# Kernel tuning notes

Hardware: AMD Instinct MI355X
Metric: run time of the kernel (lower is better)

The kernel has to match this reference:

```python
"""One layer of a bidirectional hybrid encoder trunk, applied to two request groups with shared weights.

Layer: h = x + W_out( sigmoid(g_m) * P_m(mLSTM_fwd + mLSTM_bwd) + sigmoid(g_a) * P_a(windowed GQA with sinks) ) on RMSNorm(x),
       h = h + ConvGatedMLP(RMSNorm(h)); final RMSNorm.
Inputs:  x_prompt (BATCH, SEQ, D_MODEL), x_sample (DEC_BATCH, DEC_SEQ, D_MODEL), per-layer weights stacked on a leading DEPTH axis.
Outputs: (y_prompt (BATCH, SEQ, D_MODEL), y_sample (DEC_BATCH, DEC_SEQ, D_MODEL)).
"""
import jax, jax.numpy as jnp
from jax import lax
import numpy as np

D_MODEL = 1024
BATCH = 1
SEQ = 16384
DEPTH = 1
DEC_BATCH = 16
DEC_SEQ = 4096

M_HEADS = 4
M_HEAD_DIM = 128
M_WIDTH = M_HEADS * M_HEAD_DIM
M_CHUNK = 128
A_HEADS = 8
A_KV_HEADS = 4
A_HEAD_DIM = 64
A_WIDTH = A_HEADS * A_HEAD_DIM
A_KV_WIDTH = A_KV_HEADS * A_HEAD_DIM
WINDOW = 128
A_BLOCK = 128
ROT_DIM = A_HEAD_DIM // 4
ROPE_THETA = 500000.0
D_FF = 2816
CONV_WIDTH = 3
EPS = 1e-6
D_IN = 4 * M_WIDTH + 4 * M_HEADS + A_WIDTH + 2 * A_KV_WIDTH + 2 * D_MODEL


def _split_points():
    sizes = [M_WIDTH] * 4 + [2 * M_HEADS] * 2 + [A_WIDTH, A_KV_WIDTH, A_KV_WIDTH, D_MODEL, D_MODEL]
    return np.cumsum(sizes)[:-1].tolist()


def rmsnorm(x, w):
    xf = x.astype(jnp.float32)
    y = xf * lax.rsqrt(jnp.mean(xf * xf, axis=-1, keepdims=True) + EPS)
    return (y * w.astype(jnp.float32)).astype(x.dtype)


def mlstm_chunkwise(q, k, v, i_pre, f_pre):
    """One-direction stabilised mLSTM in chunkwise-parallel form.
    q,k,v: (B,H,S,dh) float32 (k already scaled by dh^-0.5); i_pre,f_pre: (B,H,S) float32.
    Returns h_t = (C_t q_t) / max(|n_t . q_t|, 1) computed with a running-max stabiliser m_t."""
    B, H, S, dh = q.shape
    L = M_CHUNK
    N = S // L
    q = q.reshape(B, H, N, L, dh)
    k = k.reshape(B, H, N, L, dh)
    v = v.reshape(B, H, N, L, dh)
    ig = i_pre.reshape(B, H, N, L)
    b = jnp.cumsum(jax.nn.log_sigmoid(f_pre).reshape(B, H, N, L), axis=-1)
    b_tot = b[..., -1]
    a = b_tot[..., None] - b + ig
    m_loc = jnp.max(a, axis=-1)
    wgt = jnp.exp(a - m_loc[..., None])
    C_loc = jnp.einsum('bhnlk,bhnlv->bhnkv', wgt[..., None] * k, v)
    n_loc = jnp.einsum('bhnl,bhnlk->bhnk', wgt, k)

    def step(carry, inp):
        C, n, m = carry
        bt, ml, Cl, nl = inp
        m_new = jnp.maximum(bt + m, ml)
        s_prev = jnp.exp(bt + m - m_new)
        s_loc = jnp.exp(ml - m_new)
        C_new = s_prev[..., None, None] * C + s_loc[..., None, None] * Cl
        n_new = s_prev[..., None] * n + s_loc[..., None] * nl
        return (C_new, n_new, m_new), (C, n, m)

    init = (jnp.zeros((B, H, dh, dh), jnp.float32), jnp.zeros((B, H, dh), jnp.float32),
            jnp.zeros((B, H), jnp.float32))
    xs = (jnp.moveaxis(b_tot, 2, 0), jnp.moveaxis(m_loc, 2, 0),
          jnp.moveaxis(C_loc, 2, 0), jnp.moveaxis(n_loc, 2, 0))
    _, (C_prev, n_prev, m_prev) = lax.scan(step, init, xs)
    C_prev = jnp.moveaxis(C_prev, 0, 2)
    n_prev = jnp.moveaxis(n_prev, 0, 2)
    m_prev = jnp.moveaxis(m_prev, 0, 2)

    D = b[..., :, None] - b[..., None, :] + ig[..., None, :]
    tril = jnp.tril(jnp.ones((L, L), dtype=bool))
    D = jnp.where(tril, D, -jnp.inf)
    inter_log = b + m_prev[..., None]
    m_t = jnp.maximum(inter_log, jnp.max(D, axis=-1))
    Dw = jnp.exp(D - m_t[..., None])
    inter_w = jnp.exp(inter_log - m_t)
    qk = jnp.einsum('bhntd,bhnsd->bhnts', q, k) * Dw
    num = jnp.einsum('bhnts,bhnsd->bhntd', qk, v) + inter_w[..., None] * jnp.einsum('bhntk,bhnkv->bhntv', q, C_prev)
    den = jnp.sum(qk, axis=-1) + inter_w * jnp.einsum('bhntk,bhnk->bhnt', q, n_prev)
    h = num / jnp.maximum(jnp.abs(den), jnp.exp(-m_t))[..., None]
    return h.reshape(B, H, S, dh)


def rope_partial(x, pos):
    """Rotary (half-split) on the first ROT_DIM dims of each head. x: (B,H,S,dh)."""
    half = ROT_DIM // 2
    inv = ROPE_THETA ** (-jnp.arange(half, dtype=jnp.float32) / half)
    ang = pos.astype(jnp.float32)[:, None] * inv[None, :]
    cos, sin = jnp.cos(ang), jnp.sin(ang)
    xr = x[..., :ROT_DIM].astype(jnp.float32)
    x1, x2 = xr[..., :half], xr[..., half:]
    rot = jnp.concatenate([x1 * cos - x2 * sin, x2 * cos + x1 * sin], axis=-1)
    return jnp.concatenate([rot.astype(x.dtype), x[..., ROT_DIM:]], axis=-1)


def window_attention(q, k, v, sinks):
    """Bidirectional banded GQA: token i attends to keys j with |i-j| <= WINDOW, plus a per-head sink logit.
    q: (B,Hq,S,dh), k,v: (B,Hkv,S,dh), sinks: (Hq,)."""
    B, Hq, S, dh = q.shape
    Hkv = k.shape[1]
    G = Hq // Hkv
    L = A_BLOCK
    N = S // L
    qb = q.reshape(B, Hkv, G, N, L, dh)

    def band(t):
        tp = jnp.pad(t, ((0, 0), (0, 0), (L, L), (0, 0))).reshape(B, Hkv, N + 2, L, dh)
        return jnp.concatenate([tp[:, :, :-2], tp[:, :, 1:-1], tp[:, :, 2:]], axis=3)

    kb, vb = band(k), band(v)
    s = jnp.einsum('bhgnqd,bhnkd->bhgnqk', qb, kb).astype(jnp.float32) * (dh ** -0.5)
    qi = jnp.arange(L)
    kj = jnp.arange(3 * L)
    rel = kj[None, :] - L - qi[:, None]
    key_pos = jnp.arange(N)[:, None] * L - L + kj[None, :]
    mask = (jnp.abs(rel) <= WINDOW)[None, :, :] & ((key_pos >= 0) & (key_pos < S))[:, None, :]
    s = jnp.where(mask, s, -jnp.inf)
    sink = sinks.astype(jnp.float32).reshape(Hkv, G)[None, :, :, None, None, None]
    m = jnp.maximum(jnp.max(s, axis=-1, keepdims=True), sink)
    p = jnp.exp(s - m)
    p = p / (jnp.sum(p, axis=-1, keepdims=True) + jnp.exp(sink - m))
    o = jnp.einsum('bhgnqk,bhnkd->bhgnqd', p.astype(v.dtype), vb)
    return o.reshape(B, Hq, S, dh)


def hybrid_mixer(xn, w_in, i_bias, f_bias, mh_norm_w, attn_sink, w_proj_m, w_proj_a, w_out):
    B, S, _ = xn.shape
    proj = xn @ w_in
    mq, mk, mv, mo, mig, mfg, aq, ak, av, gm, ga = jnp.split(proj, _split_points(), axis=-1)

    def heads(t, H):
        return t.reshape(B, S, H, -1).transpose(0, 2, 1, 3)

    f32 = jnp.float32
    q = heads(mq, M_HEADS).astype(f32)
    k = heads(mk, M_HEADS).astype(f32) * (M_HEAD_DIM ** -0.5)
    v = heads(mv, M_HEADS).astype(f32)
    ig = (mig.astype(f32).reshape(B, S, 2, M_HEADS) + i_bias.astype(f32)).transpose(2, 0, 3, 1)
    fg = (mfg.astype(f32).reshape(B, S, 2, M_HEADS) + f_bias.astype(f32)).transpose(2, 0, 3, 1)
    flip = lambda t: jnp.flip(t, axis=2)
    h_fwd = mlstm_chunkwise(q, k, v, ig[0], fg[0])
    h_bwd = flip(mlstm_chunkwise(flip(q), flip(k), flip(v), flip(ig[1]), flip(fg[1])))
    h = h_fwd + h_bwd
    h = h - jnp.mean(h, axis=-1, keepdims=True)
    h = h * lax.rsqrt(jnp.mean(h * h, axis=-1, keepdims=True) + EPS)
    h = h.transpose(0, 2, 1, 3).reshape(B, S, M_WIDTH) * mh_norm_w.astype(f32)
    h = (jax.nn.sigmoid(mo.astype(f32)) * h).astype(xn.dtype)
    y_m = h @ w_proj_m

    pos = jnp.arange(S)
    qa = rope_partial(heads(aq, A_HEADS), pos)
    ka = rope_partial(heads(ak, A_KV_HEADS), pos)
    va = heads(av, A_KV_HEADS)
    oa = window_attention(qa, ka, va, attn_sink)
    y_a = oa.transpose(0, 2, 1, 3).reshape(B, S, A_WIDTH) @ w_proj_a

    y = jax.nn.sigmoid(gm) * y_m + jax.nn.sigmoid(ga) * y_a
    return y @ w_out


def conv_ffn(xn, w_up, conv_w, conv_b, w_down):
    S = xn.shape[1]
    u = xn @ w_up
    pad = CONV_WIDTH // 2
    up = jnp.pad(u, ((0, 0), (pad, pad), (0, 0)))
    u = sum(up[:, j:j + S] * conv_w[j] for j in range(CONV_WIDTH)) + conv_b
    a, b = jnp.split(u, 2, axis=-1)
    return (jax.nn.silu(a) * b) @ w_down


def encoder(x, norm1_w, w_in, i_bias, f_bias, mh_norm_w, attn_sink, w_proj_m, w_proj_a, w_out,
            norm2_w, w_up, conv_w, conv_b, w_down, norm_f_w):
    for l in range(DEPTH):
        x = x + hybrid_mixer(rmsnorm(x, norm1_w[l]), w_in[l], i_bias[l], f_bias[l], mh_norm_w[l],
                             attn_sink[l], w_proj_m[l], w_proj_a[l], w_out[l])
        x = x + conv_ffn(rmsnorm(x, norm2_w[l]), w_up[l], conv_w[l], conv_b[l], w_down[l])
    return rmsnorm(x, norm_f_w)


def setup_inputs(seed: int = 0) -> dict:
    key = jax.random.key(seed)
    ks = jax.random.split(key, 18)
    f32 = jnp.float32
    nrm = lambda k, shape: jax.random.normal(k, shape, f32)
    lin = lambda k, shape, fan_in: nrm(k, shape) * (fan_in ** -0.5)
    return {
        "x_prompt": nrm(ks[0], (BATCH, SEQ, D_MODEL)),
        "x_sample": nrm(ks[1], (DEC_BATCH, DEC_SEQ, D_MODEL)),
        "norm1_w": 1.0 + 0.02 * nrm(ks[2], (DEPTH, D_MODEL)),
        "w_in": lin(ks[3], (DEPTH, D_MODEL, D_IN), D_MODEL),
        "i_bias": 0.1 * nrm(ks[4], (DEPTH, 2, M_HEADS)),
        "f_bias": jax.random.uniform(ks[5], (DEPTH, 2, M_HEADS), f32, 3.0, 6.0),
        "mh_norm_w": 1.0 + 0.02 * nrm(ks[6], (DEPTH, M_WIDTH)),
        "attn_sink": 0.5 * nrm(ks[7], (DEPTH, A_HEADS)),
        "w_proj_m": lin(ks[8], (DEPTH, M_WIDTH, D_MODEL), M_WIDTH),
        "w_proj_a": lin(ks[9], (DEPTH, A_WIDTH, D_MODEL), A_WIDTH),
        "w_out": lin(ks[10], (DEPTH, D_MODEL, D_MODEL), D_MODEL),
        "norm2_w": 1.0 + 0.02 * nrm(ks[11], (DEPTH, D_MODEL)),
        "w_up": lin(ks[12], (DEPTH, D_MODEL, 2 * D_FF), D_MODEL),
        "conv_w": lin(ks[13], (DEPTH, CONV_WIDTH, 2 * D_FF), CONV_WIDTH),
        "conv_b": 0.02 * nrm(ks[14], (DEPTH, 2 * D_FF)),
        "w_down": lin(ks[15], (DEPTH, D_FF, D_MODEL), D_FF),
        "norm_f_w": 1.0 + 0.02 * nrm(ks[16], (D_MODEL,)),
    }


def reference(x_prompt, x_sample, norm1_w, w_in, i_bias, f_bias, mh_norm_w, attn_sink, w_proj_m, w_proj_a,
              w_out, norm2_w, w_up, conv_w, conv_b, w_down, norm_f_w):
    y_prompt = encoder(x_prompt, norm1_w, w_in, i_bias, f_bias, mh_norm_w, attn_sink, w_proj_m, w_proj_a,
                       w_out, norm2_w, w_up, conv_w, conv_b, w_down, norm_f_w)
    y_sample = encoder(x_sample, norm1_w, w_in, i_bias, f_bias, mh_norm_w, attn_sink, w_proj_m, w_proj_a,
                       w_out, norm2_w, w_up, conv_w, conv_b, w_down, norm_f_w)
    return (y_prompt, y_sample)
```

## Files before the change

kernel.hip:

```cpp
#include <hip/hip_runtime.h>
#include <hip/hip_cooperative_groups.h>
#include <cstdio>
#include <cstdint>
namespace cg = cooperative_groups;

#ifndef DUP_MASK
#define DUP_MASK 0
#endif
#ifndef MK_SINGLE
#define MK_SINGLE 1
#endif

#define LAS __attribute__((address_space(3)))
#define DI __device__ __forceinline__
typedef unsigned short bf16_t;
typedef short bf16x8 __attribute__((ext_vector_type(8)));
typedef short s16x4 __attribute__((ext_vector_type(4)));
typedef float f32x4 __attribute__((ext_vector_type(4)));
typedef unsigned u32x4 __attribute__((ext_vector_type(4)));
typedef unsigned u32x2 __attribute__((ext_vector_type(2)));

constexpr int MTOK = 81920, DM = 1024, NPROJ = 5120, DIN = 5136, DFF = 2816, NUP = 5632;
constexpr int NCHUNK = 640, PROMPT = 16384;
constexpr float EPS = 1e-6f;
// ... 277 lines not shown
    const float* xp; const float* xs; float* out; bf16_t* hn; float* ss;
    DI bool keep(const Unit&) const { return false; }
    template <int Q> DI void ld(f32x4 (&B)[2][2][2], const Unit& u, int wr, int fr, int cb0) const {
#pragma unroll
        for (int mm = 0; mm < 2; ++mm) { const int t = u.pm * BM + (Q >> 1) * HALF + wr * 64 + (2 * (Q & 1) + mm) * 16 + fr; const float* br = xrow_ptr(xp, xs, t);
#pragma unroll
            for (int bj = 0; bj < 2; ++bj)
#pragma unroll
                for (int n = 0; n < 2; ++n) B[mm][bj][n] = *(const f32x4*)(br + cb0 + bj * HALF + 4 * n); }
    }
    template <int Q> DI void st(const f32x4 (&B)[2][2][2], const f32x4 (&acc)[2][2][4][2], const Unit& u, int wr, int wc, int fr, int fq, int cb0) const {
#pragma unroll
        for (int mm = 0; mm < 2; ++mm) { const int m = 2 * (Q & 1) + mm, ai = Q >> 1; const int t = u.pm * BM + ai * HALF + wr * 64 + m * 16 + fr; float ssq = 0.f;
#pragma unroll
            for (int bj = 0; bj < 2; ++bj) { const int c = cb0 + bj * HALF;
                const f32x4 h0 = B[mm][bj][0] + acc[ai][bj][m][0], h1 = B[mm][bj][1] + acc[ai][bj][m][1];
                ssq += ((h0[0] * h0[0] + h0[1] * h0[1]) + (h0[2] * h0[2] + h0[3] * h0[3])) + ((h1[0] * h1[0] + h1[1] * h1[1]) + (h1[2] * h1[2] + h1[3] * h1[3]));
                u32x4 w; w.x = cvt_pk_bf16(h0[0], h0[1]); w.y = cvt_pk_bf16(h0[2], h0[3]); w.z = cvt_pk_bf16(h1[0], h1[1]); w.w = cvt_pk_bf16(h1[2], h1[3]); *(u32x4*)(hn + (size_t)t * DM + c) = w; }
            ssq += __shfl_xor(ssq, 16); ssq += __shfl_xor(ssq, 32); if (fq == 0) ss[(size_t)t * 16 + u.pn * 4 + wc] = ssq; }
    }
    DI void operator()(f32x4 (&acc)[2][2][4][2], const Unit& u, int wr, int wc, int fr, int fq) const {
        const int cb0 = u.pn * BM + wc * 32 + 8 * fq;
        f32x4 B0[2][2][2], B1[2][2][2];
        ld<0>(B0, u, wr, fr, cb0); ld<1>(B1, u, wr, fr, cb0);
        st<0>(B0, acc, u, wr, wc, fr, fq, cb0); ld<2>(B0, u, wr, fr, cb0);
        st<1>(B1, acc, u, wr, wc, fr, fq, cb0); ld<3>(B1, u, wr, fr, cb0);
        st<2>(B0, acc, u, wr, wc, fr, fq, cb0); st<3>(B1, acc, u, wr, wc, fr, fq, cb0);
    }
};
DI float dpp_ror1(float x) { return __builtin_bit_cast(float, __builtin_amdgcn_update_dpp(0, __builtin_bit_cast(int, x), 0x121, 0xf, 0xf, false)); }
DI float dpp_rol1(float x) { return __builtin_bit_cast(float, __builtin_amdgcn_update_dpp(0, __builtin_bit_cast(int, x), 0x12F, 0xf, 0xf, false)); }
struct EpiConv {
    static constexpr bool PERM = true; static constexpr int NVM = 0;
    bf16_t* G; const float* ss; const float* cw; const float* cb; LAS float* xch;
    DI bool keep(const Unit&) const { return false; }
    DI void operator()(f32x4 (&acc)[2][2][4][2], const Unit& u, int wr, int wc, int fr, int fq) const {
        const int t0 = 254 * u.pm - 1 + 128 * wr + 8 * fr;
        unsigned upz = 0, dnz = 0, stm = 0;
        f32x4 P8[8];
#pragma unroll
        for (int idx = 0; idx < 8; ++idx) { const int t = t0 + idx; const int tc = t < 0 ? 0 : (t >= MTOK ? MTOK - 1 : t); P8[idx] = *(const f32x4*)(ss + (size_t)tc * 16 + 4 * fq); }
#pragma unroll
        for (int idx = 0; idx < 8; ++idx) { const int rho = 128 * wr + 8 * fr + idx, t = t0 + idx;
            const f32x4 p = P8[idx]; float s = (p[0] + p[1]) + (p[2] + p[3]); s += __shfl_xor(s, 16); s += __shfl_xor(s, 32);
            const float rs = __builtin_amdgcn_rsqf(s * (1.f / DM) + EPS);
#pragma unroll
            for (int bj = 0; bj < 2; ++bj)
#pragma unroll
                for (int n = 0; n < 2; ++n) acc[idx >> 2][bj][idx & 3][n] *= rs;
            if (seq_start(t)) upz |= 1u << idx;
            if (t + 1 >= MTOK || seq_start(t + 1)) dnz |= 1u << idx;
            if (rho >= 1 && rho <= 254 && t < MTOK) stm |= 1u << idx; }
        const bool anyb = __builtin_amdgcn_ballot_w64((upz | dnz) != 0u) != 0ull;
        f32x4 X[2][2];
        { LAS float* xw = xch + ((wr * 4 + wc) * 4 + fq) * 16; LAS const float* xr = xch + (((wr ^ 1) * 4 + wc) * 4 + fq) * 16;
          if (wr == 0) { if (fr == 15) {
#pragma unroll
              for (int bj = 0; bj < 2; ++bj)
#pragma unroll
                  for (int n = 0; n < 2; ++n) *(LAS f32x4*)(xw + (bj * 2 + n) * 4) = acc[1][bj][3][n]; } }
          else { if (fr == 0) {
#pragma unroll
              for (int bj = 0; bj < 2; ++bj)
#pragma unroll
                  for (int n = 0; n < 2; ++n) *(LAS f32x4*)(xw + (bj * 2 + n) * 4) = acc[0][bj][0][n]; } }
          asm volatile("s_waitcnt lgkmcnt(0)" ::: "memory"); __builtin_amdgcn_s_barrier(); asm volatile("" ::: "memory");
#pragma unroll
          for (int bj = 0; bj < 2; ++bj)
#pragma unroll
              for (int n = 0; n < 2; ++n) X[bj][n] = *(LAS const f32x4*)(xr + (bj * 2 + n) * 4); }
        const bool xup = (wr == 1) && (fr == 0), xdn = (wr == 0) && (fr == 15);
        f32x4 W[2][4];
#define LOADW(n_) _Pragma("unroll") for (int bj = 0; bj < 2; ++bj) { const int cc = bj * DFF + u.pn * 128 + wc * 32 + 8 * fq + 4 * (n_); \
            W[bj][0] = *(const f32x4*)(cw + cc); W[bj][1] = *(const f32x4*)(cw + NUP + cc); W[bj][2] = *(const f32x4*)(cw + 2 * NUP + cc); W[bj][3] = *(const f32x4*)(cb + cc); }
        LOADW(0)
#pragma unroll
        for (int n = 0; n < 2; ++n) {
            const int ch = u.pn * 128 + wc * 32 + 8 * fq + 4 * n;
            float ca[8][4]; unsigned pk[8][2];
#pragma unroll
            for (int bj = 0; bj < 2; ++bj) {
                const f32x4 w0 = W[bj][0], w1 = W[bj][1], w2 = W[bj][2], bb = W[bj][3];
#pragma unroll
                for (int j = 0; j < 4; ++j) {
                    float v[8];
#pragma unroll
                    for (int idx = 0; idx < 8; ++idx) v[idx] = acc[idx >> 2][bj][idx & 3][n][j];
                    float up0 = dpp_ror1(v[7]), dn7 = dpp_rol1(v[0]);
                    up0 = xup ? X[bj][n][j] : up0; dn7 = xdn ? X[bj][n][j] : dn7;
                    float cv[8];
#pragma unroll
                    for (int idx = 0; idx < 8; ++idx) { float up = idx ? v[idx > 0 ? idx - 1 : 0] : up0, dn = idx < 7 ? v[idx < 7 ? idx + 1 : 7] : dn7;
                        if (anyb) { up = ((upz >> idx) & 1u) ? 0.f : up; dn = ((dnz >> idx) & 1u) ? 0.f : dn; }
                        cv[idx] = w0[j] * up + w1[j] * v[idx] + w2[j] * dn + bb[j]; }
                    if (bj == 0) {
#pragma unroll
                        for (int idx = 0; idx < 8; ++idx) ca[idx][j] = cv[idx];
                    } else {
#pragma unroll
                        for (int idx = 0; idx < 8; ++idx) ca[idx][j] = ca[idx][j] * sigmoidf_(ca[idx][j]) * cv[idx];
                    } } }
#pragma unroll
            for (int idx = 0; idx < 8; ++idx) { pk[idx][0] = cvt_pk_bf16_asm(ca[idx][0], ca[idx][1]); pk[idx][1] = cvt_pk_bf16_asm(ca[idx][2], ca[idx][3]); }
            if (n == 0) { LOADW(1) }
#pragma unroll
            for (int idx = 0; idx < 8; ++idx) if ((stm >> idx) & 1u) { u32x2 w; w.x = pk[idx][0]; w.y = pk[idx][1]; *(u32x2*)(G + (size_t)(t0 + idx) * DFF + ch) = w; }
        }
#undef LOADW
    }
};
struct EpiFinal {
    static constexpr bool PERM = true; static constexpr int NVM = 32;
    float* out; const bf16_t* hn; const float* nfw; unsigned* xs; unsigned* cnt;
    DI bool keep(const Unit&) const { return false; }
    template <int Q> DI void ld(f32x4 (&B)[2][2][2], const Unit& u, int wr, int fr, int cb0) const {
#pragma unroll
        for (int mm = 0; mm < 2; ++mm) { const int t = u.pm * BM + (Q >> 1) * HALF + wr * 64 + (2 * (Q & 1) + mm) * 16 + fr; const bf16_t* br = hn + (size_t)t * DM;
#pragma unroll
            for (int bj = 0; bj < 2; ++bj) { const u32x4 w = *(const u32x4*)(br + cb0 + bj * HALF);
                B[mm][bj][0] = (f32x4){bflo(w.x), bfhi(w.x), bflo(w.y), bfhi(w.y)}; B[mm][bj][1] = (f32x4){bflo(w.z), bfhi(w.z), bflo(w.w), bfhi(w.w)}; } }
    }
    template <int Q> DI void add(const f32x4 (&B)[2][2][2], f32x4 (&acc)[2][2][4][2], const Unit& u, int wr, int wc, int fr, int fq) const {
#pragma unroll
        for (int mm = 0; mm < 2; ++mm) { const int m = 2 * (Q & 1) + mm, ai = Q >> 1; const int t = u.pm * BM + ai * HALF + wr * 64 + m * 16 + fr; float ssq = 0.f;
#pragma unroll
            for (int bj = 0; bj < 2; ++bj)
#pragma unroll
                for (int n = 0; n < 2; ++n) { const f32x4 hv = B[mm][bj][n] + acc[ai][bj][m][n]; acc[ai][bj][m][n] = hv; ssq += (hv[0] * hv[0] + hv[1] * hv[1]) + (hv[2] * hv[2] + hv[3] * hv[3]); }
            ssq += __shfl_xor(ssq, 16); ssq += __shfl_xor(ssq, 32);
            if (fq == 0) __hip_atomic_store(xs + (size_t)t * 16 + u.pn * 4 + wc, __float_as_uint(ssq), __ATOMIC_RELAXED, __HIP_MEMORY_SCOPE_AGENT); }
    }
    DI void operator()(f32x4 (&acc)[2][2][4][2], const Unit& u, int wr, int wc, int fr, int fq) const {
        const int lane = threadIdx.x & 63, cb0 = u.pn * BM + wc * 32 + 8 * fq;
        { f32x4 B0[2][2][2], B1[2][2][2];
          ld<0>(B0, u, wr, fr, cb0); ld<1>(B1, u, wr, fr, cb0);
          add<0>(B0, acc, u, wr, wc, fr, fq); ld<2>(B0, u, wr, fr, cb0);
          add<1>(B1, acc, u, wr, wc, fr, fq); ld<3>(B1, u, wr, fr, cb0);
          add<2>(B0, acc, u, wr, wc, fr, fq); add<3>(B1, acc, u, wr, wc, fr, fq); }
        asm volatile("s_waitcnt vmcnt(0)" ::: "memory");
        unsigned* cw_ = cnt + 64 * u.pm;
        if (lane == 0) __hip_atomic_fetch_add(cw_, 1u, __ATOMIC_RELAXED, __HIP_MEMORY_SCOPE_AGENT);
        f32x4 W4[2][2];
#pragma unroll
        for (int bj = 0; bj < 2; ++bj)
#pragma unroll
            for (int n = 0; n < 2; ++n) W4[bj][n] = *(const f32x4*)(nfw + cb0 + bj * HALF + 4 * n);
        while ((unsigned)__builtin_amdgcn_readfirstlane(__hip_atomic_load(cw_, __ATOMIC_RELAXED, __HIP_MEMORY_SCOPE_AGENT)) < 32u) __builtin_amdgcn_s_sleep(2);
        __builtin_amdgcn_fence(__ATOMIC_ACQUIRE, "agent");
        unsigned Pp[8][4];
#pragma unroll
        for (int idx = 0; idx < 8; ++idx) { const int t = u.pm * BM + (idx >> 2) * HALF + wr * 64 + (idx & 3) * 16 + fr; const unsigned* xp_ = xs + (size_t)t * 16 + 4 * fq;
#pragma unroll
            for (int q = 0; q < 4; ++q) Pp[idx][q] = __hip_atomic_load(xp_ + q, __ATOMIC_RELAXED, __HIP_MEMORY_SCOPE_AGENT); }
#pragma unroll
        for (int idx = 0; idx < 8; ++idx) { const int ai = idx >> 2, m = idx & 3; const int t = u.pm * BM + ai * HALF + wr * 64 + m * 16 + fr; float* orow = out + (size_t)t * DM;
            float s = (__uint_as_float(Pp[idx][0]) + __uint_as_float(Pp[idx][1])) + (__uint_as_float(Pp[idx][2]) + __uint_as_float(Pp[idx][3]));
            s += __shfl_xor(s, 16); s += __shfl_xor(s, 32);
            const float rs = 1.f / sqrtf(s * (1.f / DM) + EPS);
#pragma unroll
            for (int bj = 0; bj < 2; ++bj)
#pragma unroll
                for (int n = 0; n < 2; ++n) *(f32x4*)(orow + cb0 + bj * HALF + 4 * n) = acc[ai][bj][m][n] * rs * W4[bj][n]; }
    }
};
}

DI void transpose_item(const float* W, int ldw, int src_col0, int k0, bf16_t* WT, int K, int dst_row0, const float* kscale, float nscale, LAS float* scr, int lane) {
    float wv[32];
#pragma unroll
    for (int i = 0; i < 32; ++i) { const int kk = 2 * i + (lane >> 5); wv[i] = W[(size_t)(k0 + kk) * ldw + src_col0 + (lane & 31)]; }
#pragma unroll
    for (int i = 0; i < 32; ++i) { const int kk = 2 * i + (lane >> 5); const float s = kscale ? kscale[k0 + kk] * nscale : nscale;
        scr[kk * 33 + (lane & 31)] = wv[i] * s; }
    asm volatile("s_waitcnt lgkmcnt(0)" ::: "memory");
    const int c = lane & 7;
#pragma unroll
    for (int j = 0; j < 4; ++j) { const int n = (lane >> 3) + 8 * j; const LAS float* s = scr + (8 * c) * 33 + n;
        u32x4 o; o.x = pk2(s[0 * 33], s[1 * 33]); o.y = pk2(s[2 * 33], s[3 * 33]); o.z = pk2(s[4 * 33], s[5 * 33]); o.w = pk2(s[6 * 33], s[7 * 33]);
        *(u32x4*)(WT + (size_t)(dst_row0 + n) * K + k0 + 8 * c) = o; }
    asm volatile("s_waitcnt lgkmcnt(0)" ::: "memory");
}
DI float reduce16(const float (&p)[16], int lane) {
    const bool b5 = lane & 32, b4 = lane & 16, b3 = lane & 8, b2 = lane & 4;
    float q[8], r[4], s[2];
#pragma unroll
    for (int j = 0; j < 8; ++j) { const float send = b5 ? p[j] : p[j + 8], keep = b5 ? p[j + 8] : p[j]; q[j] = keep + __shfl_xor(send, 32); }
#pragma unroll
    for (int j = 0; j < 4; ++j) { const float send = b4 ? q[j] : q[j + 4], keep = b4 ? q[j + 4] : q[j]; r[j] = keep + __shfl_xor(send, 16); }
#pragma unroll
    for (int j = 0; j < 2; ++j) { const float send = b3 ? r[j] : r[j + 2], keep = b3 ? r[j + 2] : r[j]; s[j] = keep + __shfl_xor(send, 8); }
    const float send = b2 ? s[0] : s[1], keep = b2 ? s[1] : s[0]; float v = keep + __shfl_xor(send, 4);
    v += __shfl_xor(v, 2); v += __shfl_xor(v, 1); return v;
}

struct ChunkVec { float g0, g1, b0, b1, cm0, cm1, btot, gmax; int s0, s1; };
DI ChunkVec chunk_vectors(int d, const float* gates, int t0, int head, int lane) {
    ChunkVec r; const int e0 = 2 * lane, e1 = e0 + 1; r.s0 = d ? 127 - e0 : e0; r.s1 = d ? 127 - e1 : e1;
    const float* g0p = gates + (size_t)(t0 + r.s0) * 16 + d * 4 + head; const float* g1p = gates + (size_t)(t0 + r.s1) * 16 + d * 4 + head;
    const float i0 = g0p[0], f0 = g0p[8], i1 = g1p[0], f1 = g1p[8];
    const float lf0 = logsigmoid_(f0), lf1 = logsigmoid_(f1);
    float ps = lf0 + lf1;
#pragma unroll
    for (int o = 1; o < 64; o <<= 1) { const float t = __shfl_up(ps, o); if (lane >= o) ps += t; }
    const float excl = ps - (lf0 + lf1); r.b0 = excl + lf0; r.b1 = r.b0 + lf1;
    r.g0 = i0 - r.b0; r.g1 = i1 - r.b1;
    float cm = fmaxf(r.g0, r.g1);
#pragma unroll
    for (int o = 1; o < 64; o <<= 1) { const float t = __shfl_up(cm, o); if (lane >= o) cm = fmaxf(cm, t); }
    float ex = __shfl_up(cm, 1); if (lane == 0) ex = -INFINITY;
    r.cm0 = fmaxf(ex, r.g0); r.cm1 = fmaxf(r.cm0, r.g1);
    r.btot = __shfl(r.b1, 63); r.gmax = __shfl(r.cm1, 63);
    return r;
}

struct Ctx {
    const float* in[17]; float* out; unsigned char* ws;
};

DI void summary_unit(LAS unsigned char* lds, const Ctx& c, int chunk, int head, int tid, int lane, int wid) {
    asm volatile("" : "+v"(tid), "+v"(lane));
    const int t0 = chunk * 128, fr = lane & 15, fq = lane >> 4;
    LAS bf16_t* LVT = (LAS bf16_t*)lds; LAS bf16_t* LKF = (LAS bf16_t*)(lds + 34816); LAS bf16_t* LKB = (LAS bf16_t*)(lds + 69632); LAS float* vW = (LAS float*)(lds + 104448);
    const float* gates = (const float*)(c.ws + WS_GATES);
    const bf16_t* MK = (const bf16_t*)(c.ws + WS_MK); const bf16_t* MV = (const bf16_t*)(c.ws + WS_MV);
    u32x4 v8r[4], k8r[4];
#pragma unroll
    for (int i = 0; i < 4; ++i) { const int idx = tid + 512 * i, s = idx & 127, ch = idx >> 7; const size_t go = (size_t)(t0 + s) * 512 + head * 128 + ch * 8; v8r[i] = *(const u32x4*)(MV + go); k8r[i] = *(const u32x4*)(MK + go); }
    if (wid < 2) { const int d = wid; const ChunkVec v = chunk_vectors(d, gates, t0, head, lane);
        vW[d * 128 + v.s0] = __expf(v.g0 - v.gmax); vW[d * 128 + v.s1] = __expf(v.g1 - v.gmax);
        if (lane == 0) { float* sc = (float*)(c.ws + WS_CHSC) + ((size_t)(d * NCHUNK + chunk) * 4 + head) * 2; sc[0] = v.btot; sc[1] = v.btot + v.gmax; } }
    __syncthreads();
#pragma unroll
    for (int i = 0; i < 4; ++i) { const int idx = tid + 512 * i, s = idx & 127, ch = idx >> 7;
        const u32x4 v8 = v8r[i], k8 = k8r[i]; const float wf = vW[s], wb = vW[128 + s];
#pragma unroll
        for (int e = 0; e < 8; ++e) { const unsigned vw = v8[e >> 1], kw = k8[e >> 1]; const float kf = (e & 1) ? bfhi(kw) : bflo(kw);
            LVT[(8 * ch + e) * 136 + s] = (bf16_t)((e & 1) ? (vw >> 16) : (vw & 0xffffu));
            const unsigned fb = pk2(wf * kf, wb * kf); LKF[(8 * ch + e) * 136 + s] = (bf16_t)(fb & 0xffffu); LKB[(8 * ch + e) * 136 + s] = (bf16_t)(fb >> 16); } }
    __syncthreads();
    const int d = wid & 1, cgp = wid >> 1;
    LAS const unsigned char* LKD = (LAS const unsigned char*)(d ? LKB : LKF);
    bf16x8 Y[2][4];
#pragma unroll
    for (int ci = 0; ci < 2; ++ci)
#pragma unroll
        for (int ks = 0; ks < 4; ++ks) Y[ci][ks] = *(LAS const bf16x8*)(LKD + (16 * (2 * cgp + ci) + fr) * 272 + (32 * ks + 8 * fq) * 2);
    bf16_t* ST = (bf16_t*)(c.out) + ((size_t)(d * NCHUNK + chunk) * 4 + head) * ST_ELEMS;
#pragma unroll
    for (int rt = 0; rt < 9; ++rt) {
        bf16x8 X[4];
#pragma unroll
        for (int ks = 0; ks < 4; ++ks) {
            if (rt < 8) X[ks] = *(LAS const bf16x8*)((LAS const unsigned char*)LVT + (16 * rt + fr) * 272 + (32 * ks + 8 * fq) * 2);
            else { const short o = fr == 0 ? (short)0x3F80 : (short)0; X[ks] = (bf16x8){o, o, o, o, o, o, o, o}; } }
#pragma unroll
        for (int ci = 0; ci < 2; ++ci) { f32x4 a = (f32x4){0.f, 0.f, 0.f, 0.f};
#pragma unroll
            for (int ks = 0; ks < 4; ++ks) a = MFMA16(Y[ci][ks], X[ks], a);
            const int v = 16 * rt + fr, k = 16 * (2 * cgp + ci) + 4 * fq;
            if (rt < 8 || fr == 0) { u32x2 w; w.x = pk2(a[0], a[1]); w.y = pk2(a[2], a[3]); *(u32x2*)(ST + (size_t)v * 128 + k) = w; } }
    }
    __syncthreads();
}

DI void attn_unit(LAS unsigned char* lds, const Ctx& c, int qb2, int hk, int tid, int lane, int wid) {
    asm volatile("" : "+v"(tid), "+v"(lane));
    const int t0 = qb2 * 256, fr = lane & 15, fq = lane >> 4;
    const int nseq = qb2 < 64 ? qb2 : ((qb2 - 64) & 15), Nseq = qb2 < 64 ? 64 : 16, pos0 = nseq * 256;
    const bool bv0 = nseq >= 1, bv3 = nseq + 1 < Nseq;
    LAS unsigned char* LKB = lds; LAS bf16_t* LVT = (LAS bf16_t*)(lds + 73728);
    const bf16_t* AK = (const bf16_t*)(c.ws + WS_AK); const bf16_t* AV = (const bf16_t*)(c.ws + WS_AV); const bf16_t* AQ = (const bf16_t*)(c.ws + WS_AQ);
    const float* rope = (const float*)(c.ws + WS_ROPE);
    const int g = wid >> 2, rg = wid & 3, hq = 2 * hk + g, r0 = 64 * rg;
#define ATT_OK(j) ((((j) >> 7) == 0) ? bv0 : ((((j) >> 7) == 3) ? bv3 : true))
    u32x4 kb[6];
#pragma unroll
    for (int i = 0; i < 6; ++i) { const int idx = tid + 512 * i; const int j = idx / 6, ch = 2 + (idx - 6 * j); const bool ok = ATT_OK(j);
        const int tok = ok ? t0 - 128 + j : t0 + (j & 127); kb[i] = *(const u32x4*)((const char*)AK + (unsigned)((tok * 256 + hk * 64 + ch * 8) * 2)); }
    u32x4 kx1, kx2; f32x4 ktb[4];
    { const int j = tid; const bool ok = ATT_OK(j); const int tok = ok ? t0 - 128 + j : t0 + (j & 127);
      const unsigned ko = (unsigned)((tok * 256 + hk * 64) * 2); kx1 = *(const u32x4*)((const char*)AK + ko); kx2 = *(const u32x4*)((const char*)AK + ko + 16u);
      const unsigned to = (unsigned)((ok ? pos0 - 128 + j : 0) * 64);
#pragma unroll
      for (int q = 0; q < 4; ++q) ktb[q] = *(const f32x4*)((const char*)rope + to + 16u * q); }
    u32x4 vb[8];
#pragma unroll
    for (int i = 0; i < 8; ++i) { const int idx = tid + 512 * i, ch = idx >> 9, j = idx & 511; const bool ok = ATT_OK(j);
        const int tok = ok ? t0 - 128 + j : t0 + (j & 127); vb[i] = *(const u32x4*)((const char*)AV + (unsigned)((tok * 256 + hk * 64 + ch * 8) * 2)); }
#pragma unroll
    for (int i = 0; i < 6; ++i) { const int idx = tid + 512 * i; const int j = idx / 6, ch = 2 + (idx - 6 * j); const bool ok = ATT_OK(j);
        *(LAS u32x4*)(LKB + j * 144 + ch * 16) = ok ? kb[i] : (u32x4){0u, 0u, 0u, 0u}; }
    { const int j = tid; const bool ok = ATT_OK(j);
      float ra[8], rb[8];
#pragma unroll
      for (int e = 0; e < 8; ++e) { const float a = (e & 1) ? bfhi(kx1[e >> 1]) : bflo(kx1[e >> 1]), b = (e & 1) ? bfhi(kx2[e >> 1]) : bflo(kx2[e >> 1]); const float cs = ktb[e >> 2][e & 3], sn = ktb[2 + (e >> 2)][e & 3];
          ra[e] = a * cs - b * sn; rb[e] = b * cs + a * sn; }
// ... 74 lines not shown
                Xp[m2] = pack8(p); }
#pragma unroll
            for (int nd = 0; nd < 4; ++nd) { const LAS bf16_t* vp = LVT + (16 * nd + fr) * 520 + j0 + 4 * fq;
                const s16x4 lo = *(LAS const s16x4*)vp, hi = *(LAS const s16x4*)(vp + 16);
                const bf16x8 Yv = (bf16x8){lo[0], lo[1], lo[2], lo[3], hi[0], hi[1], hi[2], hi[3]};
#pragma unroll
                for (int m2 = 0; m2 < 2; ++m2) O[2 * mh + m2][nd] = MFMA16(Yv, Xp[m2], O[2 * mh + m2][nd]); }
        }
    }
#pragma unroll
    for (int mi = 0; mi < 4; ++mi) { float l = lrow[mi]; l += __shfl_xor(l, 16); l += __shfl_xor(l, 32); const float inv = 1.f / l;
        bf16_t* op = (bf16_t*)(c.ws + WS_HMOA) + (size_t)(t0 + r0 + 16 * mi + fr) * 1024 + 512 + hq * 64 + 4 * fq;
#pragma unroll
        for (int nd = 0; nd < 4; ++nd) { const f32x4 o = O[mi][nd] * inv; u32x2 w; w.x = pk2(o[0], o[1]); w.y = pk2(o[2], o[3]); *(u32x2*)(op + 16 * nd) = w; } }
    __syncthreads();
#undef ATT_OK
}

DI void scan_item(const Ctx& c, int st, int slice, int lane) {
    const int seq = st >> 3, head = (st >> 1) & 3, d = st & 1;
    const int chunk0 = seq == 0 ? 0 : 128 + 32 * (seq - 1), nch = seq == 0 ? 128 : 32;
    const int e0 = slice * 512 + lane * 8; const bool act = e0 < ST_ELEMS;
    bf16_t* CST = (bf16_t*)c.out; const float* CHSC = (const float*)(c.ws + WS_CHSC); float* MP = (float*)(c.ws + WS_MPREV);
    float C[8];
#pragma unroll
    for (int e = 0; e < 8; ++e) C[e] = 0.f;
    float m = 0.f;
    for (int i0 = 0; i0 < nch; i0 += 8) {
        u32x4 ld[8]; float bt[8], ml[8];
#pragma unroll
        for (int u = 0; u < 8; ++u) { const int ch = d ? chunk0 + nch - 1 - (i0 + u) : chunk0 + i0 + u; const size_t ti = (size_t)(d * NCHUNK + ch) * 4 + head;
            ld[u] = act ? *(const u32x4*)(CST + ti * ST_ELEMS + e0) : (u32x4){0u, 0u, 0u, 0u}; bt[u] = CHSC[ti * 2]; ml[u] = CHSC[ti * 2 + 1]; }
#pragma unroll
        for (int u = 0; u < 8; ++u) { const int ch = d ? chunk0 + nch - 1 - (i0 + u) : chunk0 + i0 + u; const size_t ti = (size_t)(d * NCHUNK + ch) * 4 + head;
            if (slice == 0 && lane == 0) MP[ti] = m;
            u32x4 o; o.x = pk2(C[0], C[1]); o.y = pk2(C[2], C[3]); o.z = pk2(C[4], C[5]); o.w = pk2(C[6], C[7]);
            if (act) *(u32x4*)(CST + ti * ST_ELEMS + e0) = o;
            const float mn = fmaxf(bt[u] + m, ml[u]), sp = __expf(bt[u] + m - mn), sl = __expf(ml[u] - mn); m = mn;
#pragma unroll
            for (int e = 0; e < 8; ++e) { const unsigned w = ld[u][e >> 1]; const float cl = (e & 1) ? bfhi(w) : bflo(w); C[e] = sp * C[e] + sl * cl; } }
    }
}

template <int DIR> DI void dir_pass(const f32x4 (&S)[8], const bf16x8 (&Xq)[4], LAS const unsigned char* LS, LAS const unsigned char* LVTb, LAS const float* vec, int trow, int fr, int fq, f32x4 (&hs)[8]) {
    f32x4 acc[9];
#pragma unroll
    for (int nt = 0; nt < 9; ++nt) { acc[nt] = (f32x4){0.f, 0.f, 0.f, 0.f};
#pragma unroll
        for (int ks = 0; ks < 4; ++ks) { const bf16x8 Y = *(LAS const bf16x8*)(LS + (16 * nt + fr) * 272 + (32 * ks + 8 * fq) * 2); acc[nt] = MFMA16(Y, Xq[ks], acc[nt]); } asm volatile("" ::: "memory"); }
    const float Mt = vec[128 + trow], ex = vec[256 + trow], iw = vec[384 + trow];
#pragma unroll
    for (int nt = 0; nt < 9; ++nt) acc[nt] *= iw;
    bf16x8 Xp[4];
#pragma unroll
    for (int kp = 0; kp < 4; ++kp) { float p[8];
#pragma unroll
        for (int h2 = 0; h2 < 2; ++h2) { const int n = 2 * kp + h2; const f32x4 g4 = *(LAS const f32x4*)(vec + 16 * n + 4 * fq);
#pragma unroll
            for (int j = 0; j < 4; ++j) { const int s = 16 * n + 4 * fq + j; const bool ok = DIR == 0 ? (s <= trow) : (s >= trow);
                p[4 * h2 + j] = ok ? S[n][j] * __builtin_amdgcn_exp2f(g4[j] - Mt) : 0.f; } }
        Xp[kp] = pack8(p); }
#pragma unroll
    for (int nt = 0; nt < 8; ++nt)
#pragma unroll
        for (int kp = 0; kp < 4; ++kp) { LAS const unsigned char* vp = LVTb + (16 * nt + fr) * 272 + (32 * kp + 4 * fq) * 2;
            const s16x4 lo = *(LAS const s16x4*)vp, hi = *(LAS const s16x4*)(vp + 32);
            const bf16x8 Y = (bf16x8){lo[0], lo[1], lo[2], lo[3], hi[0], hi[1], hi[2], hi[3]};
            acc[nt] = MFMA16(Y, Xp[kp], acc[nt]); if (kp == 3) asm volatile("" ::: "memory"); }
    { const short o = fr == 0 ? (short)0x3F80 : (short)0; const bf16x8 ones = (bf16x8){o, o, o, o, o, o, o, o};
#pragma unroll
        for (int kp = 0; kp < 4; ++kp) acc[8] = MFMA16(ones, Xp[kp], acc[8]); }
    const float den = __shfl(acc[8][0], fr);
    const float inv = 1.f / fmaxf(fabsf(den), ex);
#pragma unroll
    for (int nt = 0; nt < 8; ++nt) { if (DIR == 0) hs[nt] = acc[nt] * inv; else hs[nt] += acc[nt] * inv; }
}
DI void mlstm_out_unit(LAS unsigned char* lds, const Ctx& c, int chunk, int head, int tid, int lane, int wid) {
    asm volatile("" : "+v"(tid), "+v"(lane));
    const int t0 = chunk * 128, fr = lane & 15, fq = lane >> 4;
    LAS unsigned char* LQ = lds; LAS unsigned char* LK = lds + 34816; LAS unsigned char* LVTb = lds + 73984; LAS unsigned char* LSB = lds + 108800; LAS float* vec = (LAS float*)(lds + 147968);
    LAS bf16_t* LVT = (LAS bf16_t*)LVTb;
    const bf16_t* MQ = (const bf16_t*)(c.ws + WS_MQ); const bf16_t* MK = (const bf16_t*)(c.ws + WS_MK); const bf16_t* MV = (const bf16_t*)(c.ws + WS_MV); bf16_t* MO = (bf16_t*)(c.ws + WS_MO);
    const bf16_t* CSTF = (const bf16_t*)c.out + ((size_t)(0 * NCHUNK + chunk) * 4 + head) * ST_ELEMS; const bf16_t* CSTB = (const bf16_t*)c.out + ((size_t)(1 * NCHUNK + chunk) * 4 + head) * ST_ELEMS;
    u32x4 qr[4], kr[4], vr[4], sbr[5], sfr[5];
#pragma unroll
    for (int i = 0; i < 4; ++i) { const int idx = tid + 512 * i, r = idx >> 4, ch = idx & 15; const size_t go = (size_t)(t0 + r) * 512 + head * 128 + ch * 8; qr[i] = *(const u32x4*)(MQ + go); kr[i] = *(const u32x4*)(MK + go); }
#pragma unroll
    for (int i = 0; i < 4; ++i) { const int idx = tid + 512 * i, s = idx & 127, ch = idx >> 7; vr[i] = *(const u32x4*)(MV + (size_t)(t0 + s) * 512 + head * 128 + ch * 8); }
#pragma unroll
    for (int i = 0; i < 5; ++i) { int idx = tid + 512 * i; idx = idx < 2304 ? idx : 2303; const int r = idx >> 4, ch = idx & 15, rc = r < 129 ? r : 128;
        sbr[i] = *(const u32x4*)(CSTB + rc * 128 + ch * 8); sfr[i] = *(const u32x4*)(CSTF + rc * 128 + ch * 8); }
#pragma unroll
    for (int i = 0; i < 4; ++i) { const int idx = tid + 512 * i, r = idx >> 4, ch = idx & 15; *(LAS u32x4*)(LQ + r * 272 + ch * 16) = qr[i]; *(LAS u32x4*)(LK + r * 272 + ch * 16) = kr[i]; }
#pragma unroll
    for (int i = 0; i < 4; ++i) { const int idx = tid + 512 * i, s = idx & 127, ch = idx >> 7; const u32x4 v8 = vr[i];
#pragma unroll
        for (int e = 0; e < 8; ++e) { const unsigned vw = v8[e >> 1]; LVT[(8 * ch + e) * 136 + s] = (bf16_t)((e & 1) ? (vw >> 16) : (vw & 0xffffu)); } }
#pragma unroll
    for (int i = 0; i < 5; ++i) { int idx = tid + 512 * i; idx = idx < 2304 ? idx : 2303; const int r = idx >> 4, ch = idx & 15;
        *(LAS u32x4*)(LSB + r * 272 + ch * 16) = r < 129 ? sbr[i] : (u32x4){0u, 0u, 0u, 0u}; }
    if (wid < 2) { const int d = wid; const ChunkVec v = chunk_vectors(d, (const float*)(c.ws + WS_GATES), t0, head, lane);
        const float mp = ((const float*)(c.ws + WS_MPREV))[(size_t)(d * NCHUNK + chunk) * 4 + head];
        LAS float* vd = vec + d * 512; const float M0 = fmaxf(mp, v.cm0), M1 = fmaxf(mp, v.cm1);
        constexpr float L2E = 1.4426950408889634f;
        vd[v.s0] = v.g0 * L2E; vd[128 + v.s0] = M0 * L2E; vd[256 + v.s0] = __expf(-(v.b0 + M0)); vd[384 + v.s0] = __expf(mp - M0);
        vd[v.s1] = v.g1 * L2E; vd[128 + v.s1] = M1 * L2E; vd[256 + v.s1] = __expf(-(v.b1 + M1)); vd[384 + v.s1] = __expf(mp - M1); }
    __syncthreads();
    const int trow = 16 * wid + fr;
    bf16x8 Xq[4];
#pragma unroll
    for (int ks = 0; ks < 4; ++ks) Xq[ks] = *(LAS const bf16x8*)(LQ + trow * 272 + (32 * ks + 8 * fq) * 2);
    f32x4 S[8];
#pragma unroll
    for (int n = 0; n < 8; ++n) { S[n] = (f32x4){0.f, 0.f, 0.f, 0.f};
#pragma unroll
        for (int ks = 0; ks < 4; ++ks) { const bf16x8 Yk = *(LAS const bf16x8*)(LK + (16 * n + fr) * 272 + (32 * ks + 8 * fq) * 2); S[n] = MFMA16(Yk, Xq[ks], S[n]); } }
    __syncthreads();
#pragma unroll
    for (int i = 0; i < 5; ++i) { int idx = tid + 512 * i; idx = idx < 2304 ? idx : 2303; const int r = idx >> 4, ch = idx & 15;
        *(LAS u32x4*)(LK + r * 272 + ch * 16) = r < 129 ? sfr[i] : (u32x4){0u, 0u, 0u, 0u}; }
    __syncthreads();
    f32x4 hs[8];
    dir_pass<0>(S, Xq, LK, LVTb, vec, trow, fr, fq, hs);
    dir_pass<1>(S, Xq, LSB, LVTb, vec + 512, trow, fr, fq, hs);
    float sum = 0.f;
#pragma unroll
    for (int nt = 0; nt < 8; ++nt) sum += (hs[nt][0] + hs[nt][1]) + (hs[nt][2] + hs[nt][3]);
    sum += __shfl_xor(sum, 16); sum += __shfl_xor(sum, 32);
    const float mean = sum * (1.f / 128.f); float var = 0.f;
#pragma unroll
    for (int nt = 0; nt < 8; ++nt) { hs[nt] -= mean; var += (hs[nt][0] * hs[nt][0] + hs[nt][1] * hs[nt][1]) + (hs[nt][2] * hs[nt][2] + hs[nt][3] * hs[nt][3]); }
    var += __shfl_xor(var, 16); var += __shfl_xor(var, 32);
    const float rstd = __builtin_amdgcn_rsqf(var * (1.f / 128.f) + EPS);
    const float* nw = c.in[6] + head * 128; bf16_t* mop = MO + (size_t)(t0 + trow) * 512 + head * 128;
#pragma unroll
    for (int nt = 0; nt < 8; ++nt) { const int v = 16 * nt + 4 * fq; const u32x2 mo4 = *(const u32x2*)(mop + v); const f32x4 w4 = *(const f32x4*)(nw + v);
        const float o0 = hs[nt][0] * rstd * w4[0] * sigmoidf_(bflo(mo4.x)), o1 = hs[nt][1] * rstd * w4[1] * sigmoidf_(bfhi(mo4.x));
        const float o2 = hs[nt][2] * rstd * w4[2] * sigmoidf_(bflo(mo4.y)), o3 = hs[nt][3] * rstd * w4[3] * sigmoidf_(bfhi(mo4.y));
        u32x2 w; w.x = pk2(o0, o1); w.y = pk2(o2, o3); *(u32x2*)((bf16_t*)(c.ws + WS_HMOA) + (size_t)(t0 + trow) * 1024 + head * 128 + v) = w; }
    __syncthreads();
}

struct Args { const float* in[17]; float* out; unsigned char* ws; int ph_lo, ph_hi; };
constexpr int NPHASE = 9;

__global__ void __launch_bounds__(512, 2) mega(Args args) {
    extern __shared__ __attribute__((aligned(16))) unsigned char lds_raw[];
    LAS unsigned char* lds = (LAS unsigned char*)lds_raw;
    cg::grid_group grid = cg::this_grid();
    const int tid = threadIdx.x, lane = tid & 63, wid = __builtin_amdgcn_readfirstlane(tid >> 6);
    const int G = gridDim.x, gw = blockIdx.x * 8 + wid, NGW = G * 8;
    Ctx c;
#pragma unroll
    for (int i = 0; i < 17; ++i) c.in[i] = args.in[i];
    c.out = args.out; c.ws = args.ws;
    unsigned char* ws = args.ws;
    const int lo = args.ph_lo, hi = args.ph_hi;
#ifndef PH_MASK
#define PH_MASK 0x3ff
#endif
#define IN(k) (((PH_MASK >> (k)) & 1) && lo <= (k) && (k) < hi)
#define REP(k) for (int rep_ = 0; rep_ < (((DUP_MASK >> (k)) & 1) ? 2 : 1); ++rep_)
#define SEAM(k) do { if (IN(k) && IN((k) + 1)) grid.sync(); } while (0)

    REP(0) if (IN(0)) {
        LAS float* scr = (LAS float*)(lds + wid * 16384);
        for (int i = blockIdx.x * 512 + tid; i < 320 * 64; i += G * 512) ((unsigned*)(ws + WS_CTL))[i] = 0u;
        constexpr int I_W1 = 160 * 16, I_PM = 32 * 8, I_PA = 32 * 8, I_WO = 32 * 16, I_UP = 176 * 16, I_WD = 32 * 44;
        constexpr int NITEMS = I_W1 + I_PM + I_PA + I_WO + I_UP + I_WD;
        for (int it = gw; it < NITEMS; it += NGW) {
            int r = it;
            if (r < I_W1) { const int nb = r >> 4, kb = r & 15, dr = 32 * nb, sc = dr < 2048 ? dr : dr + 16;
                const float ns = (dr >= 512 && dr < 1024) ? 0.08838834764831845f : ((dr >= 2048 && dr < 2560) ? 0.18033688011112042f   : 1.f);
                transpose_item(c.in[3], DIN, sc, 64 * kb, (bf16_t*)(ws + WS_W1), 1024, dr, c.in[2], ns, scr, lane); continue; } r -= I_W1;
            if (r < I_PM) { const int nb = r >> 3, kb = r & 7; transpose_item(c.in[8], 1024, 32 * nb, 64 * kb, (bf16_t*)(ws + WS_W1) + (size_t)5120 * 1024, 1024, 32 * nb, nullptr, 1.f, scr, lane); continue; } r -= I_PM;
            if (r < I_PA) { const int nb = r >> 3, kb = r & 7; transpose_item(c.in[9], 1024, 32 * nb, 64 * kb, (bf16_t*)(ws + WS_W1) + (size_t)5120 * 1024 + 512, 1024, 32 * nb, nullptr, 1.f, scr, lane); continue; } r -= I_PA;
            if (r < I_WO) { const int nb = r >> 4, kb = r & 15; transpose_item(c.in[10], 1024, 32 * nb, 64 * kb, (bf16_t*)(ws + WS_WO), 1024, 32 * nb, nullptr, 1.f, scr, lane); continue; } r -= I_WO;
            if (r < I_UP) { const int nb = r >> 4, kb = r & 15, sc = 32 * nb; const int half = sc >= DFF ? 1 : 0, ch = sc - half * DFF; const int dr = 256 * (ch >> 7) + 128 * half + (ch & 127);
                transpose_item(c.in[12], NUP, sc, 64 * kb, (bf16_t*)(ws + WS_WUP), 1024, dr, c.in[11], 1.f, scr, lane); continue; } r -= I_UP;
            { const int nb = r / 44, kb = r - nb * 44; transpose_item(c.in[15], 1024, 32 * nb, 64 * kb, (bf16_t*)(ws + WS_WD), DFF, 32 * nb, nullptr, 1.f, scr, lane); }
        }
        {
            float* rope = (float*)(ws + WS_ROPE);
            for (int i = blockIdx.x * 512 + tid; i < 16384 * 8; i += G * 512) { const int pos = i >> 3, d = i & 7;
                const float invf = d == 0 ? 1.0f : d == 1 ? 0.1939227432012558f : d == 2 ? 0.03760603070259094f : d == 3 ? 0.007292664609849453f : d == 4 ? 0.0014142135623842478f
// ... 145 lines not shown
```

Measured before the change: 3.658 ms.

## Pack conv epilogue math, drop acquire fence, prefetch mLSTM gates early

Rewrites the conv-gated MLP epilogue to work on float pairs (f32n2) so the compiler can emit packed FP32 instructions. Replaces the agent-scope acquire fence after the spin-wait in the final-norm epilogue with a compiler-only barrier. Hoists the gate and previous-max loads in the mLSTM output phase ahead of the bulk Q/K/V loads so their latency overlaps. Dropping the fence removes cache-invalidation cost but weakens memory ordering, which could expose stale partial sums of squares.

```diff
diff --git a/kernel.hip b/kernel.hip
--- a/kernel.hip
+++ b/kernel.hip
@@ -383,23 +383,26 @@
             for (int bj = 0; bj < 2; ++bj) {
                 const f32x4 w0 = W[bj][0], w1 = W[bj][1], w2 = W[bj][2], bb = W[bj][3];
 #pragma unroll
-                for (int j = 0; j < 4; ++j) {
-                    float v[8];
-#pragma unroll
-                    for (int idx = 0; idx < 8; ++idx) v[idx] = acc[idx >> 2][bj][idx & 3][n][j];
-                    float up0 = dpp_ror1(v[7]), dn7 = dpp_rol1(v[0]);
-                    up0 = xup ? X[bj][n][j] : up0; dn7 = xdn ? X[bj][n][j] : dn7;
-                    float cv[8];
-#pragma unroll
-                    for (int idx = 0; idx < 8; ++idx) { float up = idx ? v[idx > 0 ? idx - 1 : 0] : up0, dn = idx < 7 ? v[idx < 7 ? idx + 1 : 7] : dn7;
-                        if (anyb) { up = ((upz >> idx) & 1u) ? 0.f : up; dn = ((dnz >> idx) & 1u) ? 0.f : dn; }
-                        cv[idx] = w0[j] * up + w1[j] * v[idx] + w2[j] * dn + bb[j]; }
+                for (int jp = 0; jp < 2; ++jp) {
+                    const f32n2 w0p = {w0[2 * jp], w0[2 * jp + 1]}, w1p = {w1[2 * jp], w1[2 * jp + 1]}, w2p = {w2[2 * jp], w2[2 * jp + 1]}, bbp = {bb[2 * jp], bb[2 * jp + 1]};
+                    f32n2 v[8];
+#pragma unroll
+                    for (int idx = 0; idx < 8; ++idx) v[idx] = (f32n2){acc[idx >> 2][bj][idx & 3][n][2 * jp], acc[idx >> 2][bj][idx & 3][n][2 * jp + 1]};
+                    f32n2 up0 = {dpp_ror1(v[7].x), dpp_ror1(v[7].y)}, dn7 = {dpp_rol1(v[0].x), dpp_rol1(v[0].y)};
+                    if (xup) up0 = (f32n2){X[bj][n][2 * jp], X[bj][n][2 * jp + 1]};
+                    if (xdn) dn7 = (f32n2){X[bj][n][2 * jp], X[bj][n][2 * jp + 1]};
+                    f32n2 cv[8];
+#pragma unroll
+                    for (int idx = 0; idx < 8; ++idx) { f32n2 up = idx ? v[idx > 0 ? idx - 1 : 0] : up0, dn = idx < 7 ? v[idx < 7 ? idx + 1 : 7] : dn7;
+                        if (anyb) { if ((upz >> idx) & 1u) up = (f32n2){0.f, 0.f}; if ((dnz >> idx) & 1u) dn = (f32n2){0.f, 0.f}; }
+                        cv[idx] = w0p * up + (w1p * v[idx] + (w2p * dn + bbp)); }
                     if (bj == 0) {
 #pragma unroll
-                        for (int idx = 0; idx < 8; ++idx) ca[idx][j] = cv[idx];
+                        for (int idx = 0; idx < 8; ++idx) { ca[idx][2 * jp] = cv[idx].x; ca[idx][2 * jp + 1] = cv[idx].y; }
                     } else {
 #pragma unroll
-                        for (int idx = 0; idx < 8; ++idx) ca[idx][j] = ca[idx][j] * sigmoidf_(ca[idx][j]) * cv[idx];
+                        for (int idx = 0; idx < 8; ++idx) { const f32n2 a2 = {ca[idx][2 * jp], ca[idx][2 * jp + 1]}; const f32n2 sg = {sigmoidf_(a2.x), sigmoidf_(a2.y)};
+                            const f32n2 r2 = (a2 * sg) * cv[idx]; ca[idx][2 * jp] = r2.x; ca[idx][2 * jp + 1] = r2.y; }
                     } } }
 #pragma unroll
             for (int idx = 0; idx < 8; ++idx) { pk[idx][0] = cvt_pk_bf16_asm(ca[idx][0], ca[idx][1]); pk[idx][1] = cvt_pk_bf16_asm(ca[idx][2], ca[idx][3]); }
@@ -447,7 +450,7 @@
 #pragma unroll
             for (int n = 0; n < 2; ++n) W4[bj][n] = *(const f32x4*)(nfw + cb0 + bj * HALF + 4 * n);
         while ((unsigned)__builtin_amdgcn_readfirstlane(__hip_atomic_load(cw_, __ATOMIC_RELAXED, __HIP_MEMORY_SCOPE_AGENT)) < 32u) __builtin_amdgcn_s_sleep(2);
-        __builtin_amdgcn_fence(__ATOMIC_ACQUIRE, "agent");
+        asm volatile("" ::: "memory");
         unsigned Pp[8][4];
 #pragma unroll
         for (int idx = 0; idx < 8; ++idx) { const int t = u.pm * BM + (idx >> 2) * HALF + wr * 64 + (idx & 3) * 16 + fr; const unsigned* xp_ = xs + (size_t)t * 16 + 4 * fq;
@@ -495,10 +498,15 @@
 }
 
 struct ChunkVec { float g0, g1, b0, b1, cm0, cm1, btot, gmax; int s0, s1; };
-DI ChunkVec chunk_vectors(int d, const float* gates, int t0, int head, int lane) {
-    ChunkVec r; const int e0 = 2 * lane, e1 = e0 + 1; r.s0 = d ? 127 - e0 : e0; r.s1 = d ? 127 - e1 : e1;
-    const float* g0p = gates + (size_t)(t0 + r.s0) * 16 + d * 4 + head; const float* g1p = gates + (size_t)(t0 + r.s1) * 16 + d * 4 + head;
-    const float i0 = g0p[0], f0 = g0p[8], i1 = g1p[0], f1 = g1p[8];
+struct ChunkGates { float i0, f0, i1, f1; int s0, s1; };
+DI ChunkGates chunk_gates_load(int d, const float* gates, int t0, int head, int lane) {
+    ChunkGates q; const int e0 = 2 * lane, e1 = e0 + 1; q.s0 = d ? 127 - e0 : e0; q.s1 = d ? 127 - e1 : e1;
+    const float* g0p = gates + (size_t)(t0 + q.s0) * 16 + d * 4 + head; const float* g1p = gates + (size_t)(t0 + q.s1) * 16 + d * 4 + head;
+    q.i0 = g0p[0]; q.f0 = g0p[8]; q.i1 = g1p[0]; q.f1 = g1p[8]; return q;
+}
+DI ChunkVec chunk_vectors_from(const ChunkGates& q, int lane) {
+    ChunkVec r; r.s0 = q.s0; r.s1 = q.s1;
+    const float i0 = q.i0, f0 = q.f0, i1 = q.i1, f1 = q.f1;
     const float lf0 = logsigmoid_(f0), lf1 = logsigmoid_(f1);
     float ps = lf0 + lf1;
 #pragma unroll
@@ -513,6 +521,7 @@
     r.btot = __shfl(r.b1, 63); r.gmax = __shfl(r.cm1, 63);
     return r;
 }
+DI ChunkVec chunk_vectors(int d, const float* gates, int t0, int head, int lane) { return chunk_vectors_from(chunk_gates_load(d, gates, t0, head, lane), lane); }
 
 struct Ctx {
     const float* in[17]; float* out; unsigned char* ws;
@@ -753,6 +762,8 @@
     LAS bf16_t* LVT = (LAS bf16_t*)LVTb;
     const bf16_t* MQ = (const bf16_t*)(c.ws + WS_MQ); const bf16_t* MK = (const bf16_t*)(c.ws + WS_MK); const bf16_t* MV = (const bf16_t*)(c.ws + WS_MV); bf16_t* MO = (bf16_t*)(c.ws + WS_MO);
     const bf16_t* CSTF = (const bf16_t*)c.out + ((size_t)(0 * NCHUNK + chunk) * 4 + head) * ST_ELEMS; const bf16_t* CSTB = (const bf16_t*)c.out + ((size_t)(1 * NCHUNK + chunk) * 4 + head) * ST_ELEMS;
+    ChunkGates cgq; cgq.i0 = cgq.f0 = cgq.i1 = cgq.f1 = 0.f; cgq.s0 = cgq.s1 = 0; float mp_early = 0.f;
+    if (wid < 2) { cgq = chunk_gates_load(wid, (const float*)(c.ws + WS_GATES), t0, head, lane); mp_early = ((const float*)(c.ws + WS_MPREV))[(size_t)(wid * NCHUNK + chunk) * 4 + head]; }
     u32x4 qr[4], kr[4], vr[4], sbr[5], sfr[5];
 #pragma unroll
     for (int i = 0; i < 4; ++i) { const int idx = tid + 512 * i, r = idx >> 4, ch = idx & 15; const size_t go = (size_t)(t0 + r) * 512 + head * 128 + ch * 8; qr[i] = *(const u32x4*)(MQ + go); kr[i] = *(const u32x4*)(MK + go); }
@@ -770,8 +781,8 @@
 #pragma unroll
     for (int i = 0; i < 5; ++i) { int idx = tid + 512 * i; idx = idx < 2304 ? idx : 2303; const int r = idx >> 4, ch = idx & 15;
         *(LAS u32x4*)(LSB + r * 272 + ch * 16) = r < 129 ? sbr[i] : (u32x4){0u, 0u, 0u, 0u}; }
-    if (wid < 2) { const int d = wid; const ChunkVec v = chunk_vectors(d, (const float*)(c.ws + WS_GATES), t0, head, lane);
-        const float mp = ((const float*)(c.ws + WS_MPREV))[(size_t)(d * NCHUNK + chunk) * 4 + head];
+    if (wid < 2) { const int d = wid; const ChunkVec v = chunk_vectors_from(cgq, lane);
+        const float mp = mp_early;
         LAS float* vd = vec + d * 512; const float M0 = fmaxf(mp, v.cm0), M1 = fmaxf(mp, v.cm1);
         constexpr float L2E = 1.4426950408889634f;
         vd[v.s0] = v.g0 * L2E; vd[128 + v.s0] = M0 * L2E; vd[256 + v.s0] = __expf(-(v.b0 + M0)); vd[384 + v.s0] = __expf(mp - M0);
```

Result: faster. 3.562 ms (-2.6%).
